# Kernel tuning notes

Hardware: AMD Instinct MI355X
Metric: run time of the kernel (lower is better)

## Reference

```python
"""Hybrid decoder layer (Hymba-style parallel head groups) with two causal token mixers.

Each layer is a single mixer sub-layer with sandwich RMSNorm and adaLN conditioning:
  shift, scale, gate = split(W_ada silu(c) + b_ada)
  h   = RMSNorm_pre(x) * (1 + scale) + shift
  P   = h @ W_in   (one combined projection, columns partitioned among head groups)
  gMLP groups  : u * (tril(W_s) LN(v) + b) within 128-position chunks, times silu(gate_g)
  retention    : multi-scale decayed retention (chunkwise recurrent), GroupNorm, times silu(gate_r)
  y   = RMSNorm_post(concat(gmlp, retention) @ W_out)
  x  <- x + gate * y

Inputs : x (BATCH, SEQ, D_MODEL) f32, c (BATCH, D_MODEL) f32, positions (BATCH, SEQ) int32,
         per-layer parameters stacked along a leading DEPTH axis.
Output : (BATCH, SEQ, D_MODEL).
"""
import jax, jax.numpy as jnp
from jax import lax
import numpy as np

D_MODEL = 1024
BATCH = 16
SEQ = 2048
DEPTH = 1

CHUNK = 128
MIX_WIDTH = D_MODEL
GMLP_WIDTH = MIX_WIDTH // 2
GMLP_GROUP_DIM = 128
N_GMLP_GROUPS = GMLP_WIDTH // GMLP_GROUP_DIM
RET_WIDTH = MIX_WIDTH - GMLP_WIDTH
RET_HEAD_DIM = 128
N_RET_HEADS = RET_WIDTH // RET_HEAD_DIM
ROPE_THETA = 10000.0
EPS = 1e-6
PROJ_SIZES = [GMLP_WIDTH, GMLP_WIDTH, GMLP_WIDTH, RET_WIDTH, RET_WIDTH, RET_WIDTH, RET_WIDTH]
PROJ_WIDTH = sum(PROJ_SIZES)
PROJ_SPLITS = [int(i) for i in np.cumsum(PROJ_SIZES)[:-1]]


def rmsnorm(x, g):
    xf = x.astype(jnp.float32)
    y = xf * lax.rsqrt(jnp.mean(xf * xf, axis=-1, keepdims=True) + EPS)
    return (y * g.astype(jnp.float32)).astype(x.dtype)


def group_layernorm(x, g):
    xf = x.astype(jnp.float32)
    mu = jnp.mean(xf, axis=-1, keepdims=True)
    var = jnp.mean(jnp.square(xf - mu), axis=-1, keepdims=True)
    return ((xf - mu) * lax.rsqrt(var + EPS) * g.astype(jnp.float32)).astype(x.dtype)


def rotary(x, positions):
    half = x.shape[-1] // 2
    inv_freq = 1.0 / (ROPE_THETA ** (jnp.arange(half, dtype=jnp.float32) / half))
    ang = positions.astype(jnp.float32)[..., None] * inv_freq
    cos = jnp.cos(ang)[:, :, None, :].astype(x.dtype)
    sin = jnp.sin(ang)[:, :, None, :].astype(x.dtype)
    x1, x2 = x[..., :half], x[..., half:]
    return jnp.concatenate([x1 * cos - x2 * sin, x2 * cos + x1 * sin], axis=-1)


def gmlp_branch(u, v, gate, ln_g, w_s, b_s):
    B, S, _ = u.shape
    nc = S // CHUNK
    v = v.reshape(B, nc, CHUNK, N_GMLP_GROUPS, GMLP_GROUP_DIM)
    v = group_layernorm(v, ln_g.reshape(N_GMLP_GROUPS, GMLP_GROUP_DIM))
    causal = jnp.tril(jnp.ones((CHUNK, CHUNK), dtype=w_s.dtype))
    ws = w_s * causal[None]
    mixed = jnp.einsum('gts,bnsgd->bntgd', ws, v) + b_s.T[None, None, :, :, None]
    out = u.reshape(B, nc, CHUNK, N_GMLP_GROUPS, GMLP_GROUP_DIM) * mixed
    return out.reshape(B, S, GMLP_WIDTH) * jax.nn.silu(gate)


def retention_branch(q, k, v, gate, positions, gn_g):
    B, S, _ = q.shape
    nc = S // CHUNK
    H, Dh = N_RET_HEADS, RET_HEAD_DIM
    q = rotary(q.reshape(B, S, H, Dh), positions)
    k = rotary(k.reshape(B, S, H, Dh), positions) * (Dh ** -0.5)
    v = v.reshape(B, S, H, Dh)
    q = q.reshape(B, nc, CHUNK, H, Dh)
    k = k.reshape(B, nc, CHUNK, H, Dh)
    v = v.reshape(B, nc, CHUNK, H, Dh)

    log_gamma = jnp.log(1.0 - 2.0 ** (-5.0 - jnp.arange(H, dtype=jnp.float32)))
    idx = jnp.arange(CHUNK, dtype=jnp.float32)
    diff = idx[:, None] - idx[None, :]
    decay_mask = jnp.where(diff[None] >= 0,
                           jnp.exp(jnp.maximum(diff, 0.0)[None] * log_gamma[:, None, None]),
                           0.0)

    scores = jnp.einsum('bnqhd,bnkhd->bnhqk', q, k) * decay_mask[None, None]
    intra = jnp.einsum('bnhqk,bnkhe->bnqhe', scores, v)

    k_decay = jnp.exp((CHUNK - 1.0 - idx)[:, None] * log_gamma[None, :])
    kv_chunk = jnp.einsum('bnkhd,bnkhe,kh->bnhde', k, v, k_decay)
    chunk_decay = jnp.exp(CHUNK * log_gamma)[None, :, None, None]

    def step(state, kv):
        return state * chunk_decay + kv, state

    init = jnp.zeros_like(kv_chunk[:, 0])
    _, states = lax.scan(step, init, jnp.moveaxis(kv_chunk, 1, 0))
    states = jnp.moveaxis(states, 0, 1)

    q_decay = jnp.exp((idx + 1.0)[:, None] * log_gamma[None, :])
    cross = jnp.einsum('bnqhd,bnhde,qh->bnqhe', q, states, q_decay)

    o = (intra + cross).reshape(B, S, H, Dh)
    o = group_layernorm(o, gn_g.reshape(H, Dh)).astype(gate.dtype)
    return o.reshape(B, S, RET_WIDTH) * jax.nn.silu(gate)


def hybrid_layer(x, c, positions, w_ada, b_ada, g_pre, w_in, gmlp_ln_g, gmlp_ws, gmlp_bs,
                 ret_gn_g, w_out, g_post):
    mod = jnp.einsum('bd,de->be', jax.nn.silu(c), w_ada) + b_ada
    shift, scale, gate = jnp.split(mod, 3, axis=-1)
    h = rmsnorm(x, g_pre) * (1.0 + scale[:, None, :]) + shift[:, None, :]
    proj = jnp.einsum('bsd,de->bse', h, w_in)
    gu, gv, gg, rq, rk, rv, rg = jnp.split(proj, PROJ_SPLITS, axis=-1)
    y_gmlp = gmlp_branch(gu, gv, gg, gmlp_ln_g, gmlp_ws, gmlp_bs)
    y_ret = retention_branch(rq, rk, rv, rg, positions, ret_gn_g)
    y = jnp.concatenate([y_gmlp, y_ret], axis=-1)
    y = rmsnorm(jnp.einsum('bsm,md->bsd', y, w_out), g_post)
    return x + gate[:, None, :] * y


def setup_inputs(seed: int = 0) -> dict:
    key = jax.random.key(seed)
    ks = jax.random.split(key, 14)
    f32 = jnp.float32
    x = jax.random.normal(ks[0], (BATCH, SEQ, D_MODEL), f32)
    c = jax.random.normal(ks[1], (BATCH, D_MODEL), f32)
    positions = jnp.broadcast_to(jnp.arange(SEQ, dtype=jnp.int32)[None, :], (BATCH, SEQ))
    w_ada = jax.random.normal(ks[2], (DEPTH, D_MODEL, 3 * D_MODEL), f32) * (0.5 * D_MODEL ** -0.5)
    b_ada = jax.random.normal(ks[3], (DEPTH, 3 * D_MODEL), f32) * 0.02
    g_pre = 1.0 + 0.02 * jax.random.normal(ks[4], (DEPTH, D_MODEL), f32)
    w_in = jax.random.normal(ks[5], (DEPTH, D_MODEL, PROJ_WIDTH), f32) * (D_MODEL ** -0.5)
    gmlp_ln_g = 1.0 + 0.02 * jax.random.normal(ks[6], (DEPTH, GMLP_WIDTH), f32)
    gmlp_ws = jax.random.normal(ks[7], (DEPTH, N_GMLP_GROUPS, CHUNK, CHUNK), f32) * (CHUNK ** -0.5)
    gmlp_bs = 1.0 + 0.02 * jax.random.normal(ks[8], (DEPTH, N_GMLP_GROUPS, CHUNK), f32)
    ret_gn_g = 1.0 + 0.02 * jax.random.normal(ks[9], (DEPTH, RET_WIDTH), f32)
    w_out = jax.random.normal(ks[10], (DEPTH, MIX_WIDTH, D_MODEL), f32) * (MIX_WIDTH ** -0.5)
    g_post = 1.0 + 0.02 * jax.random.normal(ks[11], (DEPTH, D_MODEL), f32)
    return {"x": x, "c": c, "positions": positions, "w_ada": w_ada, "b_ada": b_ada,
            "g_pre": g_pre, "w_in": w_in, "gmlp_ln_g": gmlp_ln_g, "gmlp_ws": gmlp_ws,
            "gmlp_bs": gmlp_bs, "ret_gn_g": ret_gn_g, "w_out": w_out, "g_post": g_post}


def reference(x, c, positions, w_ada, b_ada, g_pre, w_in, gmlp_ln_g, gmlp_ws, gmlp_bs,
              ret_gn_g, w_out, g_post):
    for layer in range(DEPTH):
        x = hybrid_layer(x, c, positions, w_ada[layer], b_ada[layer], g_pre[layer], w_in[layer],
                         gmlp_ln_g[layer], gmlp_ws[layer], gmlp_bs[layer], ret_gn_g[layer],
                         w_out[layer], g_post[layer])
    return x
```

## Files before the change

kernel.hip:

```cpp
#include <hip/hip_runtime.h>
#include <stdint.h>
#include <stdio.h>

typedef __attribute__((ext_vector_type(8))) short bf16x8;
typedef __attribute__((ext_vector_type(4))) float f32x4;
typedef unsigned short u16;
#define DEVFN __device__ __forceinline__
#define NTHREADS 512
#define LAS __attribute__((address_space(3)))

#define OFF_BAR    0ull
#define OFF_MOD    16384ull
#define OFF_WINF   262144ull
#define OFF_WOUTF  7602176ull
#define OFF_WS     9699328ull
#define OFF_H      16777216ull
#define OFF_Y      83886080ull
#define OFF_QD     150994944ull
#define OFF_SG     184549376ull
#define OFF_INTRA  218103808ull
#define OFF_KV     285212672ull
#define OFF_ST     352321536ull
#define OFF_TAB    385875968ull
#define OFF_Z      OFF_H

#define SM_SMALL   139264
#define SM_BARW    147456
#define SM_TOTAL   (147456 + 16)

struct P {
    const float* x; const float* c; const int* pos; const float* w_ada; const float* b_ada; const float* g_pre;
    const float* w_in; const float* ln_g; const float* gws; const float* gbs; const float* gn_g; const float* w_out;
    const float* g_post; float* out; char* ws;
    int ph_lo, ph_hi;
};

DEVFN u16 f2bf(float f) {
    uint32_t u = __float_as_uint(f);
    u += 0x7fffu + ((u >> 16) & 1u);
    return (u16)(u >> 16);
}
DEVFN float bf2f(u16 h) { return __uint_as_float(((uint32_t)h) << 16); }
DEVFN uint32_t pack2(float a, float b) { return (uint32_t)f2bf(a) | ((uint32_t)f2bf(b) << 16); }
DEVFN uint2 pack4(float a, float b, float c, float d) { uint2 r; r.x = pack2(a, b); r.y = pack2(c, d); return r; }
DEVFN float silu(float x) { return x * __builtin_amdgcn_rcpf(1.0f + __expf(-x)); }
DEVFN float swap1(float v) { return __int_as_float(__builtin_amdgcn_update_dpp(0, __float_as_int(v), 0xB1, 0xF, 0xF, true)); }
DEVFN uint32_t pair_pack(float a, float b, int odd) {
    const float recv = swap1(odd ? a : b);
    return odd ? pack2(recv, b) : pack2(a, recv);
}
DEVFN int swz(int row, int chunk) { return row * 256 + ((chunk ^ (row & 15)) << 4); }
DEVFN bf16x8 frag(const char* base, int tile, int ks, int fr, int fq) {
    return *(const bf16x8*)(base + swz(tile * 16 + fr, ks * 4 + fq));
}
DEVFN f32x4 mfma16(bf16x8 a, bf16x8 b, f32x4 c) { return __builtin_amdgcn_mfma_f32_16x16x32_bf16(a, b, c, 0, 0, 0); }

#define XB_TMO      128
#define XB_XCNT(j)  (256  + 64 * (j))
#define XB_XSUB(j)  (1280 + 64 * (j))
#define XB_XGEN(j)  (2304 + 64 * (j))
#define XB_TOP      3328
#define XB_TOPGEN   3392
#define XCD_BAR_WORDS 3456
#define XB_SPIN_CAP (1u << 22)
DEVFN unsigned xb_ld(unsigned* p) { return __hip_atomic_load(p, __ATOMIC_RELAXED, __HIP_MEMORY_SCOPE_AGENT); }
DEVFN unsigned xb_add(unsigned* p, unsigned v) { return __hip_atomic_fetch_add(p, v, __ATOMIC_RELAXED, __HIP_MEMORY_SCOPE_AGENT); }
DEVFN unsigned xb_xcc_id() { return (unsigned)__builtin_amdgcn_s_getreg((3 << 11) | 20) & 0xFu; }
#define XB_SPIN(cond, bar) do { unsigned _sp = 0; while (cond) { __builtin_amdgcn_s_sleep(1); \
    if ((++_sp & 255u) == 0u) { if (xb_ld(&(bar)[XB_TMO])) break; if (_sp > XB_SPIN_CAP) { atomicAdd(&(bar)[XB_TMO], 1u); break; } } } } while (0)
struct XcdBarrier { unsigned* bar; unsigned x; volatile LAS unsigned* st; };
DEVFN XcdBarrier xcd_barrier_post(unsigned* bar, volatile LAS unsigned* st) {
    XcdBarrier b; b.bar = bar; b.x = xb_xcc_id(); b.st = st;
    if (threadIdx.x == 0) (void)xb_add(&bar[XB_XCNT(b.x)], 1u);
    return b;
}
DEVFN void xcd_barrier_complete(unsigned* bar, unsigned x, unsigned& nloc, unsigned& nx) {
    const unsigned G = gridDim.x * gridDim.y * gridDim.z;
    unsigned sum, cnt, mine, sp = 0u;
    for (;;) {
        sum = 0u; cnt = 0u; mine = 0u;
#pragma unroll
        for (unsigned j = 0; j < 16; ++j) { const unsigned c = xb_ld(&bar[XB_XCNT(j)]); sum += c; cnt += (c > 0u) ? 1u : 0u; mine = (j == x) ? c : mine; }
        if (sum == G) break;
        __builtin_amdgcn_s_sleep(1);
        if ((++sp & 255u) == 0u) { if (xb_ld(&bar[XB_TMO])) break; if (sp > XB_SPIN_CAP) { atomicAdd(&bar[XB_TMO], 1u); break; } }
    }
    nloc = mine > 0u ? mine : 1u; nx = cnt > 0u ? cnt : 1u;
}
DEVFN void xcd_barrier(const XcdBarrier& b) {
    asm volatile("s_waitcnt vmcnt(0)" ::: "memory");
    __syncthreads();
    if (threadIdx.x == 0) {
        unsigned* bar = b.bar;
        __builtin_amdgcn_s_waitcnt(0);
        unsigned nloc = b.st[0], nx = b.st[1];
        if (nloc == 0u) { xcd_barrier_complete(bar, b.x, nloc, nx); b.st[0] = nloc; b.st[1] = nx; }
        const unsigned old = xb_add(&bar[XB_XSUB(b.x)], 1u);
        const unsigned gen = old / nloc;
        if (old + 1u == (gen + 1u) * nloc) {
            __builtin_amdgcn_fence(__ATOMIC_RELEASE, "agent");
            asm volatile("s_waitcnt vmcnt(0)" ::: "memory");
            const unsigned og = xb_add(&bar[XB_TOP], 1u);
            const unsigned tg = og / nx;
            if (og + 1u == (tg + 1u) * nx) xb_add(&bar[XB_TOPGEN], 1u);
            else XB_SPIN(xb_ld(&bar[XB_TOPGEN]) == tg, bar);
            __builtin_amdgcn_fence(__ATOMIC_ACQUIRE, "agent");
            xb_add(&bar[XB_XGEN(b.x)], 1u);
            asm volatile("s_waitcnt vmcnt(0)" ::: "memory");
        } else {
            XB_SPIN(xb_ld(&bar[XB_XGEN(b.x)]) == gen, bar);
            __builtin_amdgcn_fence(__ATOMIC_ACQUIRE, "agent");
            asm volatile("s_waitcnt vmcnt(0)" ::: "memory");
        }
    }
    __syncthreads();
}

DEVFN int proj_feature(int j, int w, int nt, int c) {
    if (j < 4) return nt * 512 + j * 128 + w * 16 + c;
    const int hh = j - 4;
    if (w < 4) return (nt < 2 ? 1536 : 2048) + hh * 128 + (nt & 1) * 64 + w * 16 + c;
    if (w < 6) return 2560 + hh * 128 + (w - 4) * 64 + nt * 16 + c;
    return 3072 + hh * 128 + (w - 6) * 64 + nt * 16 + c;
}

DEVFN void phase0(const P& p, char* smem, int bid, int nb) {
    const int tid = threadIdx.x, lane = tid & 63, w = __builtin_amdgcn_readfirstlane(tid >> 6);
    const int N_MOD = 96, N_WIN = 896, N_WOUT = 256, N_WS = 16;
    const int NITEMS = N_MOD + N_WIN + N_WOUT + N_WS;
    for (int it = bid; it < NITEMS; it += nb) {
        if (it < N_MOD) {
            float* sc = (float*)smem;
            float* red = (float*)(smem + 65536);
            __syncthreads();
            for (int i = tid; i < 16384; i += NTHREADS) sc[i] = silu(p.c[i]);
            __syncthreads();
            const int col = tid & 31, kg = tid >> 5, e0 = it * 32;
            float acc[16];
#pragma unroll
            for (int b = 0; b < 16; ++b) acc[b] = 0.f;
#pragma unroll 4
            for (int dd = 0; dd < 64; ++dd) {
                const int d = kg * 64 + dd;
                const float wv = p.w_ada[(size_t)d * 3072 + e0 + col];
#pragma unroll
                for (int b = 0; b < 16; ++b) acc[b] += sc[b * 1024 + d] * wv;
            }
#pragma unroll
            for (int b = 0; b < 16; ++b) red[(kg * 16 + b) * 32 + col] = acc[b];
            __syncthreads();
            {
                const int b = tid >> 5;
                float s = p.b_ada[e0 + col];
#pragma unroll
                for (int k = 0; k < 16; ++k) s += red[(k * 16 + b) * 32 + col];
                ((float*)(p.ws + OFF_MOD))[b * 3072 + e0 + col] = s;
            }
        } else if (it < N_MOD + N_WIN) {
            const int F = (it - N_MOD) * 8 + w;
            int j, ww, ks, nt;
            if (F < 3072) { j = F / 768; int rem = F % 768; ww = rem / 96; int r2 = rem % 96; ks = r2 / 3; nt = r2 % 3; }
            else { int f2 = F - 3072; j = 4 + f2 / 1024; int rem = f2 % 1024; ww = rem / 128; int r2 = rem % 128; ks = r2 / 4; nt = r2 % 4; }
            const int f = proj_feature(j, ww, nt, lane & 15);
            const int k0 = ks * 32 + (lane >> 4) * 8;
            float v[8];
#pragma unroll
            for (int q = 0; q < 8; ++q) v[q] = p.w_in[(size_t)(k0 + q) * 3584 + f];
            uint4 o; o.x = pack2(v[0], v[1]); o.y = pack2(v[2], v[3]); o.z = pack2(v[4], v[5]); o.w = pack2(v[6], v[7]);
            ((uint4*)(p.ws + OFF_WINF))[(size_t)F * 64 + lane] = o;
        } else if (it < N_MOD + N_WIN + N_WOUT) {
            const int F = (it - N_MOD - N_WIN) * 8 + w;
            const int nt = F & 3, ks = (F >> 2) & 31, hw = F >> 7;
            const int n = hw * 64 + nt * 16 + (lane & 15);
            const int k0 = ks * 32 + (lane >> 4) * 8;
            float v[8];
#pragma unroll
            for (int q = 0; q < 8; ++q) v[q] = p.w_out[(size_t)(k0 + q) * 1024 + n];
            uint4 o; o.x = pack2(v[0], v[1]); o.y = pack2(v[2], v[3]); o.z = pack2(v[4], v[5]); o.w = pack2(v[6], v[7]);
            ((uint4*)(p.ws + OFF_WOUTF))[(size_t)F * 64 + lane] = o;
        } else {
            const int base = (it - N_MOD - N_WIN - N_WOUT) * 4096 + tid * 8;
            const int t = (base >> 7) & 127, s0 = base & 127;
            float v[8];
#pragma unroll
            for (int q = 0; q < 8; ++q) v[q] = (s0 + q <= t) ? p.gws[base + q] : 0.f;
            uint4 o; o.x = pack2(v[0], v[1]); o.y = pack2(v[2], v[3]); o.z = pack2(v[4], v[5]); o.w = pack2(v[6], v[7]);
            *(uint4*)((u16*)(p.ws + OFF_WS) + base) = o;
        }
    }
}

DEVFN void phase1(const P& p, int bid, int nb) {
    const int tid = threadIdx.x, lane = tid & 63, w = __builtin_amdgcn_readfirstlane(tid >> 6);
    const float* mod = (const float*)(p.ws + OFF_MOD);
    u16* H = (u16*)(p.ws + OFF_H);
    for (int rg = bid * 8 + w; rg < 2048; rg += nb * 8) {
        const int b = rg >> 7;

        float gs[16], sh[16];
#pragma unroll
        for (int i = 0; i < 4; ++i) {
            const int col = (i * 64 + lane) * 4;
            const float4 g = *(const float4*)(p.g_pre + col);
            const float4 s = *(const float4*)(mod + b * 3072 + 1024 + col);
            const float4 t = *(const float4*)(mod + b * 3072 + col);
            gs[i * 4 + 0] = g.x * (1.f + s.x); gs[i * 4 + 1] = g.y * (1.f + s.y); gs[i * 4 + 2] = g.z * (1.f + s.z); gs[i * 4 + 3] = g.w * (1.f + s.w);
            sh[i * 4 + 0] = t.x; sh[i * 4 + 1] = t.y; sh[i * 4 + 2] = t.z; sh[i * 4 + 3] = t.w;
        }
#pragma unroll 4
        for (int r = 0; r < 16; ++r) {
            const size_t row = (size_t)rg * 16 + r;
            const float4* xr = (const float4*)(p.x + row * 1024);
            float4 v[4];
#pragma unroll
            for (int i = 0; i < 4; ++i) v[i] = xr[i * 64 + lane];
            float ss = 0.f;
#pragma unroll
            for (int i = 0; i < 4; ++i) ss += v[i].x * v[i].x + v[i].y * v[i].y + v[i].z * v[i].z + v[i].w * v[i].w;
#pragma unroll
            for (int m = 32; m >= 1; m >>= 1) ss += __shfl_xor(ss, m);
            const float rs = rsqrtf(ss * (1.0f / 1024.0f) + 1e-6f);
#pragma unroll
            for (int i = 0; i < 4; ++i) {
                const uint2 o = pack4(v[i].x * rs * gs[i * 4 + 0] + sh[i * 4 + 0], v[i].y * rs * gs[i * 4 + 1] + sh[i * 4 + 1],
                                      v[i].z * rs * gs[i * 4 + 2] + sh[i * 4 + 2], v[i].w * rs * gs[i * 4 + 3] + sh[i * 4 + 3]);
                *(uint2*)(H + row * 1024 + (i * 64 + lane) * 4) = o;
            }
        }
    }
}

template <int NT>
DEVFN void gemm_step(const char* An, const char* Bn, const unsigned avo, const unsigned bvo, char* smem, const int cur, const int aw,
                     const int foff0, const int foff1, f32x4 (&acc)[8][NT], const bf16x8 (&bc)[2][NT], bf16x8 (&bn)[2][NT]) {
    const uint4 a0 = *(const uint4*)(An + avo), a1 = *(const uint4*)(An + (avo + 131072u));
#pragma unroll
    for (int ss = 0; ss < 2; ++ss)
#pragma unroll
        for (int nt = 0; nt < NT; ++nt) bn[ss][nt] = *(const bf16x8*)(Bn + (bvo + (unsigned)((ss * NT + nt) * 1024)));
    __builtin_amdgcn_sched_barrier(0);
    {
        bf16x8 x0 = *(const bf16x8*)(smem + cur + foff0), x1 = *(const bf16x8*)(smem + cur + 2048 + foff0);
#pragma unroll
        for (int g = 0; g < 8; ++g) {
            const int ss = g >> 2, m0 = (g & 3) * 2;
            bf16x8 y0 = x0, y1 = x1;
            if (g < 7) {
                const int gn = g + 1, fo = (gn >> 2) ? foff1 : foff0, mn = (gn & 3) * 2;
                y0 = *(const bf16x8*)(smem + cur + mn * 2048 + fo);
                y1 = *(const bf16x8*)(smem + cur + (mn + 1) * 2048 + fo);
            }
            __builtin_amdgcn_sched_barrier(0);
#pragma unroll
            for (int nt = 0; nt < NT; ++nt) {
                acc[m0][nt] = mfma16(x0, bc[ss][nt], acc[m0][nt]);
                acc[m0 + 1][nt] = mfma16(x1, bc[ss][nt], acc[m0 + 1][nt]);
            }
            x0 = y0; x1 = y1;
        }
    }
    __builtin_amdgcn_sched_barrier(0);
    *(uint4*)(smem + (cur ^ 16384) + aw) = a0;
    *(uint4*)(smem + (cur ^ 16384) + aw + 8192) = a1;
    __syncthreads();
}

template <int NT>
DEVFN void gemm_core(const u16* __restrict__ A, const bf16x8* __restrict__ Bf, char* smem, f32x4 (&acc)[8][NT]) {
    int tid_ = threadIdx.x; asm volatile("" : "+v"(tid_));
    const int tid = tid_ & 511, lane = tid & 63;
    const int fr = lane & 15, fq = lane >> 4;
    const int ar = tid >> 3, ac = tid & 7;
    const char* Ab = (const char*)A;
    const char* Bb = (const char*)Bf;
    const unsigned avo = (unsigned)(ar * 2048 + ac * 16);
    const unsigned bvo = (unsigned)(lane * 16);
    const int aw = ar * 128 + ((ac ^ (ar & 7)) << 4);
    const int foff0 = fr * 128 + (((0 + fq) ^ (fr & 7)) << 4);
    const int foff1 = fr * 128 + (((4 + fq) ^ (fr & 7)) << 4);
#pragma unroll
    for (int mt = 0; mt < 8; ++mt)
#pragma unroll
        for (int nt = 0; nt < NT; ++nt) acc[mt][nt] = (f32x4){0.f, 0.f, 0.f, 0.f};
    {
        const uint4 a0 = *(const uint4*)(Ab + avo), a1 = *(const uint4*)(Ab + (avo + 131072u));
        *(uint4*)(smem + aw) = a0;
        *(uint4*)(smem + aw + 8192) = a1;
    }
    bf16x8 b0[2][NT], b1[2][NT];
#pragma unroll
    for (int ss = 0; ss < 2; ++ss)
#pragma unroll
        for (int nt = 0; nt < NT; ++nt) b0[ss][nt] = *(const bf16x8*)(Bb + (bvo + (unsigned)((ss * NT + nt) * 1024)));
    __syncthreads();
#pragma unroll 1
    for (int k2 = 0; k2 < 8; ++k2) {
        const int n1 = 2 * k2 + 1;
        const int n2 = k2 < 7 ? 2 * k2 + 2 : 15;
        gemm_step<NT>(Ab + n1 * 128, Bb + n1 * (2 * NT * 1024), avo, bvo, smem, 0, aw, foff0, foff1, acc, b0, b1);
        gemm_step<NT>(Ab + n2 * 128, Bb + n2 * (2 * NT * 1024), avo, bvo, smem, 16384, aw, foff0, foff1, acc, b1, b0);
    }
}

#define G_VS   0
#define G_VLT  69632
#define G_WS   102400
#define G_Y    0
DEVFN void item_gmlp(const P& p, char* smem, int chunk, int g) {
    int tid_ = threadIdx.x; asm volatile("" : "+v"(tid_)); const int tid = tid_ & 511, lane = tid & 63, w = __builtin_amdgcn_readfirstlane(tid >> 6), fr = lane & 15, fq = lane >> 4;
    float* stats = (float*)(smem + SM_SMALL);
    float* bsv = (float*)(smem + SM_SMALL + 1024);
    if (tid < 128) bsv[tid] = p.gbs[g * 128 + tid];
    f32x4 acc[8][3];
    const u16* A = (const u16*)(p.ws + OFF_H) + (size_t)chunk * 128 * 1024;
    const bf16x8* Bf = (const bf16x8*)(p.ws + OFF_WINF) + ((size_t)g * 768 + w * 96) * 64;
    gemm_core<3>(A, Bf, smem, acc);
    const int d = w * 16 + fr;
    {
        float* VS = (float*)(smem + G_VS);
#pragma unroll
        for (int mt = 0; mt < 8; ++mt)
#pragma unroll
            for (int r = 0; r < 4; ++r) VS[(mt * 16 + fq * 4 + r) * 132 + d] = acc[mt][1][r];
        const uint4* wsg = (const uint4*)((const u16*)(p.ws + OFF_WS) + g * 16384);
#pragma unroll
        for (int i = 0; i < 4; ++i) {
            const int row = (tid >> 4) + 32 * i, ch = tid & 15;
            *(uint4*)(smem + G_WS + swz(row, ch)) = wsg[row * 16 + ch];
        }
    }
    __syncthreads();
    {
        const float* VS = (const float*)(smem + G_VS);
        const int row = tid >> 2, q = tid & 3;
        float v[32];
#pragma unroll
        for (int i = 0; i < 8; ++i) {
            const float4 t4 = *(const float4*)(VS + row * 132 + q * 32 + i * 4);
            v[i * 4 + 0] = t4.x; v[i * 4 + 1] = t4.y; v[i * 4 + 2] = t4.z; v[i * 4 + 3] = t4.w;
        }
        float s = 0.f;
#pragma unroll
        for (int i = 0; i < 32; ++i) s += v[i];
        s += __shfl_xor(s, 1); s += __shfl_xor(s, 2);
        const float mean = s * (1.0f / 128.0f);
        float q2 = 0.f;
#pragma unroll
        for (int i = 0; i < 32; ++i) { const float dv = v[i] - mean; q2 += dv * dv; }
        q2 += __shfl_xor(q2, 1); q2 += __shfl_xor(q2, 2);
        if (q == 0) { stats[row * 2] = mean; stats[row * 2 + 1] = rsqrtf(q2 * (1.0f / 128.0f) + 1e-6f); }
    }
    __syncthreads();
    {
        const float lg = p.ln_g[g * 128 + d];
#pragma unroll
        for (int mt = 0; mt < 8; ++mt) {
            const int s0 = mt * 16 + fq * 4;
            float o[4];
#pragma unroll
            for (int r = 0; r < 4; ++r) {
                const float2 st = *(const float2*)(stats + (s0 + r) * 2);
                o[r] = (acc[mt][1][r] - st.x) * st.y * lg;
            }
            *(uint2*)(smem + G_VLT + swz(d, s0 >> 3) + (s0 & 7) * 2) = pack4(o[0], o[1], o[2], o[3]);
        }
    }
    __syncthreads();
    {
        bf16x8 bv[4];
#pragma unroll
        for (int ks = 0; ks < 4; ++ks) bv[ks] = frag(smem + G_VLT, w, ks, fr, fq);
#pragma unroll
        for (int mt = 0; mt < 8; ++mt) {
            f32x4 m = (f32x4){0.f, 0.f, 0.f, 0.f};
#pragma unroll
            for (int ks = 0; ks < 4; ++ks)
                if (ks * 32 <= mt * 16 + 15) m = mfma16(frag(smem + G_WS, mt, ks, fr, fq), bv[ks], m);
#pragma unroll
            for (int r = 0; r < 4; ++r) {
                const int t = mt * 16 + fq * 4 + r;
                const float o = acc[mt][0][r] * (m[r] + bsv[t]) * silu(acc[mt][2][r]);
                *(u16*)(smem + G_Y + t * 272 + d * 2) = f2bf(o);
            }
        }
    }
    __syncthreads();
    {
        u16* Y = (u16*)(p.ws + OFF_Y) + (size_t)chunk * 128 * 1024 + g * 128;
#pragma unroll
        for (int i = 0; i < 4; ++i) {
            const int row = (tid >> 4) + 32 * i, ch = tid & 15;
            *(uint4*)(Y + (size_t)row * 1024 + ch * 8) = *(const uint4*)(smem + G_Y + row * 272 + ch * 16);
        }
    }
    __syncthreads();
}

#define R_Q   0
#define R_K   32768
#define R_KT  65536
#define R_VT  98304
DEVFN void item_ret(const P& p, char* smem, int chunk, int hh) {
    int tid_ = threadIdx.x; asm volatile("" : "+v"(tid_)); const int tid = tid_ & 511, lane = tid & 63, w = __builtin_amdgcn_readfirstlane(tid >> 6), fr = lane & 15, fq = lane >> 4;
    float* posf = (float*)(smem + SM_SMALL);
    float* kdec = posf + 128;
    float* qdec = posf + 256;
    const float lg = __logf(1.0f - exp2f(-5.0f - (float)hh));
    if (tid < 128) {
        posf[tid] = (float)p.pos[chunk * 128 + tid];
        kdec[tid] = expf((float)(127 - tid) * lg);
        qdec[tid] = expf((float)(tid + 1) * lg);
    }
    f32x4 acc[8][4];
    const u16* A = (const u16*)(p.ws + OFF_H) + (size_t)chunk * 128 * 1024;
    const bf16x8* Bf = (const bf16x8*)(p.ws + OFF_WINF) + ((size_t)3072 + hh * 1024 + w * 128) * 64;
    gemm_core<4>(A, Bf, smem, acc);
    const size_t base = (size_t)(chunk * 4 + hh) * 16384;
    const int odd = fr & 1;
    if (w < 4) {
        const int d = w * 16 + fr, de = d & ~1;
        const float scale = 0.08838834764831845f;
        const float invf = 1.0f / powf(10000.0f, (float)d * (1.0f / 64.0f));
#pragma unroll
        for (int mt = 0; mt < 8; ++mt) {
            float q1r[4], q2r[4], k1r[4], k2r[4];
#pragma unroll
            for (int r = 0; r < 4; ++r) {
                const float rev = (posf[mt * 16 + fq * 4 + r] * invf) * 0.15915494309189535f;
                const float frv = rev - floorf(rev);
                const float cs = __builtin_amdgcn_cosf(frv), sn = __builtin_amdgcn_sinf(frv);
                const float q1 = acc[mt][0][r], q2 = acc[mt][1][r], k1 = acc[mt][2][r], k2 = acc[mt][3][r];
                q1r[r] = q1 * cs - q2 * sn; q2r[r] = q2 * cs + q1 * sn;
                k1r[r] = (k1 * cs - k2 * sn) * scale; k2r[r] = (k2 * cs + k1 * sn) * scale;
            }
            const int t0 = mt * 16 + fq * 4;
            const float4 kd = *(const float4*)(kdec + t0);
            *(uint2*)(smem + R_KT + swz(d, t0 >> 3) + (t0 & 7) * 2) = pack4(k1r[0] * kd.x, k1r[1] * kd.y, k1r[2] * kd.z, k1r[3] * kd.w);
            *(uint2*)(smem + R_KT + swz(d + 64, t0 >> 3) + (t0 & 7) * 2) = pack4(k2r[0] * kd.x, k2r[1] * kd.y, k2r[2] * kd.z, k2r[3] * kd.w);
#pragma unroll
            for (int rp = 0; rp < 2; ++rp) {
                const int tr = t0 + rp * 2 + odd;
                *(uint32_t*)(smem + R_Q + swz(tr, de >> 3) + (de & 7) * 2) = pair_pack(q1r[rp * 2], q1r[rp * 2 + 1], odd);
                *(uint32_t*)(smem + R_Q + swz(tr, (de + 64) >> 3) + (de & 7) * 2) = pair_pack(q2r[rp * 2], q2r[rp * 2 + 1], odd);
                *(uint32_t*)(smem + R_K + swz(tr, de >> 3) + (de & 7) * 2) = pair_pack(k1r[rp * 2], k1r[rp * 2 + 1], odd);
                *(uint32_t*)(smem + R_K + swz(tr, (de + 64) >> 3) + (de & 7) * 2) = pair_pack(k2r[rp * 2], k2r[rp * 2 + 1], odd);
            }
        }
    } else if (w < 6) {
#pragma unroll
        for (int mt = 0; mt < 8; ++mt)
#pragma unroll
            for (int nt = 0; nt < 4; ++nt) {
                const int e = (w - 4) * 64 + nt * 16 + fr, t0 = mt * 16 + fq * 4;
                *(uint2*)(smem + R_VT + swz(e, t0 >> 3) + (t0 & 7) * 2) = pack4(acc[mt][nt][0], acc[mt][nt][1], acc[mt][nt][2], acc[mt][nt][3]);
            }
    } else {
        char* sgb = (char*)((u16*)(p.ws + OFF_SG) + base + (w - 6) * 64);
        const unsigned lo = (unsigned)((fq * 4 + odd) * 256 + (fr & ~1) * 2);
#pragma unroll
        for (int mt = 0; mt < 8; ++mt) {
            char* sgm = sgb + mt * 4096;
#pragma unroll
            for (int nt = 0; nt < 4; ++nt)
#pragma unroll
                for (int rp = 0; rp < 2; ++rp)
                    *(uint32_t*)(sgm + (lo + (unsigned)(rp * 512 + nt * 32))) = pair_pack(silu(acc[mt][nt][rp * 2]), silu(acc[mt][nt][rp * 2 + 1]), odd);
        }
    }
    __syncthreads();
    {
        u16* qd = (u16*)(p.ws + OFF_QD) + base;
#pragma unroll
        for (int i = 0; i < 4; ++i) {
            const int row = (tid >> 4) + 32 * i, ch = tid & 15;
            const uint4 v = *(const uint4*)(smem + R_Q + swz(row, ch));
            const float f = qdec[row];
            uint4 o;
            o.x = pack2(bf2f((u16)(v.x & 0xffff)) * f, bf2f((u16)(v.x >> 16)) * f);
            o.y = pack2(bf2f((u16)(v.y & 0xffff)) * f, bf2f((u16)(v.y >> 16)) * f);
            o.z = pack2(bf2f((u16)(v.z & 0xffff)) * f, bf2f((u16)(v.z >> 16)) * f);
            o.w = pack2(bf2f((u16)(v.w & 0xffff)) * f, bf2f((u16)(v.w >> 16)) * f);
            *(uint4*)(qd + row * 128 + ch * 8) = o;
        }
        f32x4 kv[8];
#pragma unroll
        for (int nt = 0; nt < 8; ++nt) kv[nt] = (f32x4){0.f, 0.f, 0.f, 0.f};
#pragma unroll
        for (int ks = 0; ks < 4; ++ks) {
            const bf16x8 af = frag(smem + R_VT, w, ks, fr, fq);
#pragma unroll
            for (int nt = 0; nt < 8; ++nt) kv[nt] = mfma16(af, frag(smem + R_KT, nt, ks, fr, fq), kv[nt]);
        }
        char* kvb = (char*)((u16*)(p.ws + OFF_KV) + base + w * 2048);
        const unsigned lo = (unsigned)((fq * 4 + odd) * 256 + (fr & ~1) * 2);
#pragma unroll
        for (int nt = 0; nt < 8; ++nt)
#pragma unroll
            for (int rp = 0; rp < 2; ++rp)
                *(uint32_t*)(kvb + (lo + (unsigned)(rp * 512 + nt * 32))) = pair_pack(kv[nt][rp * 2], kv[nt][rp * 2 + 1], odd);
    }
    __syncthreads();
    {
        f32x4 sa[8];
#pragma unroll
        for (int nt = 0; nt < 8; ++nt) sa[nt] = (f32x4){0.f, 0.f, 0.f, 0.f};
        bf16x8 ka[4];
#pragma unroll
        for (int ks = 0; ks < 4; ++ks) ka[ks] = frag(smem + R_K, w, ks, fr, fq);
#pragma unroll
        for (int nt = 0; nt < 8; ++nt)
            if (nt >= w) {
#pragma unroll
                for (int ks = 0; ks < 4; ++ks) sa[nt] = mfma16(ka[ks], frag(smem + R_Q, nt, ks, fr, fq), sa[nt]);
            }
#pragma unroll
        for (int nt = 0; nt < 8; ++nt) {
            const int t = nt * 16 + fr, s0 = w * 16 + fq * 4;
            float o[4];
#pragma unroll
            for (int r = 0; r < 4; ++r) {
                const int s = s0 + r;
                o[r] = (t >= s) ? sa[nt][r] * __expf((float)(t - s) * lg) : 0.f;
            }
            *(uint2*)(smem + R_KT + swz(t, s0 >> 3) + (s0 & 7) * 2) = pack4(o[0], o[1], o[2], o[3]);
        }
    }
    __syncthreads();
    {
        f32x4 ia[8];
#pragma unroll
        for (int nt = 0; nt < 8; ++nt) ia[nt] = (f32x4){0.f, 0.f, 0.f, 0.f};
#pragma unroll
        for (int ks = 0; ks < 4; ++ks)
            if (ks * 32 <= w * 16 + 15) {
                const bf16x8 af = frag(smem + R_KT, w, ks, fr, fq);
#pragma unroll
                for (int nt = 0; nt < 8; ++nt) ia[nt] = mfma16(af, frag(smem + R_VT, nt, ks, fr, fq), ia[nt]);
            }
        char* igb = (char*)((u16*)(p.ws + OFF_INTRA) + base + w * 2048);
        const unsigned lo = (unsigned)((fq * 4 + odd) * 256 + (fr & ~1) * 2);
#pragma unroll
        for (int nt = 0; nt < 8; ++nt)
#pragma unroll
            for (int rp = 0; rp < 2; ++rp)
                *(uint32_t*)(igb + (lo + (unsigned)(rp * 512 + nt * 32))) = pair_pack(ia[nt][rp * 2], ia[nt][rp * 2 + 1], odd);
    }
    __syncthreads();
}

DEVFN void phase2(const P& p, char* smem, int bid, int nb) {
    for (int it = bid; it < 2048; it += nb) {
        const int j = it >> 8, chunk = it & 255;
        if (j < 4) item_gmlp(p, smem, chunk, j);
        else item_ret(p, smem, chunk, j - 4);
    }
}

DEVFN void phase3(const P& p, int bid, int nb) {
    const u16* KV = (const u16*)(p.ws + OFF_KV);
    u16* ST = (u16*)(p.ws + OFF_ST);
    for (int i = bid * NTHREADS + threadIdx.x; i < 262144; i += nb * NTHREADS) {
        const int bh = i >> 12, b = bh >> 2, h = bh & 3, off = (i & 4095) * 4;
        const float lg = __logf(1.0f - exp2f(-5.0f - (float)h));
        const float cd = expf(128.0f * lg);
        uint2 kv[15];
#pragma unroll
        for (int n = 0; n < 15; ++n) kv[n] = *(const uint2*)(KV + (size_t)((b * 16 + n) * 4 + h) * 16384 + off);
        float4 st = make_float4(0.f, 0.f, 0.f, 0.f);
#pragma unroll
        for (int n = 0; n < 16; ++n) {
            *(uint2*)(ST + (size_t)((b * 16 + n) * 4 + h) * 16384 + off) = pack4(st.x, st.y, st.z, st.w);
            if (n < 15) {
                st.x = st.x * cd + bf2f((u16)(kv[n].x & 0xffff)); st.y = st.y * cd + bf2f((u16)(kv[n].x >> 16));
                st.z = st.z * cd + bf2f((u16)(kv[n].y & 0xffff)); st.w = st.w * cd + bf2f((u16)(kv[n].y >> 16));
            }
        }
    }
}

DEVFN void phase45(const P& p, char* smem, int bid, int nb) {
    for (int chunk = bid; chunk < 256; chunk += nb) {
        int tid_ = threadIdx.x; asm volatile("" : "+v"(tid_));
        const int tid = tid_ & 511, lane = tid & 63, w = __builtin_amdgcn_readfirstlane(tid >> 6), fr = lane & 15, fq = lane >> 4;
        const int b = chunk >> 4, odd = fr & 1;
        u16* Yg = (u16*)(p.ws + OFF_Y) + (size_t)chunk * 128 * 1024;
        {
            char* igs = smem + 32768 + w * 13056;
            char* sgs = igs + 4352;
            char* ys = igs + 8704;
            const unsigned so = (unsigned)((tid >> 4) * 256 + (tid & 15) * 16);
            const unsigned wo = (unsigned)((w * 16 + (lane >> 4)) * 256 + (lane & 15) * 16);
            const unsigned qo = (unsigned)((w * 16 + fr) * 256 + fq * 16);
            uint4 stR0, stR1, stR2, stR3, igR0, igR1, igR2, igR3, sgR0, sgR1, sgR2, sgR3;
            bf16x8 qa0, qa1, qa2, qa3;
#define P4_LOADS(HB) { \
                const char* stg = p.ws + OFF_ST + (HB); const char* igg = p.ws + OFF_INTRA + (HB); const char* sgg = p.ws + OFF_SG + (HB); const char* qdg = p.ws + OFF_QD + (HB); \
                stR0 = *(const uint4*)(stg + so); stR1 = *(const uint4*)(stg + (so + 8192u)); stR2 = *(const uint4*)(stg + (so + 16384u)); stR3 = *(const uint4*)(stg + (so + 24576u)); \
                igR0 = *(const uint4*)(igg + wo); igR1 = *(const uint4*)(igg + (wo + 1024u)); igR2 = *(const uint4*)(igg + (wo + 2048u)); igR3 = *(const uint4*)(igg + (wo + 3072u)); \
                sgR0 = *(const uint4*)(sgg + wo); sgR1 = *(const uint4*)(sgg + (wo + 1024u)); sgR2 = *(const uint4*)(sgg + (wo + 2048u)); sgR3 = *(const uint4*)(sgg + (wo + 3072u)); \
                qa0 = *(const bf16x8*)(qdg + qo); qa1 = *(const bf16x8*)(qdg + (qo + 64u)); qa2 = *(const bf16x8*)(qdg + (qo + 128u)); qa3 = *(const bf16x8*)(qdg + (qo + 192u)); }
            P4_LOADS((size_t)(chunk * 4) * 32768)
#pragma unroll
            for (int hh = 0; hh < 4; ++hh) {
                {
                    const int sr = tid >> 4, sc = tid & 15, wr = lane >> 4, wc = (lane & 15) * 16;
                    *(uint4*)(smem + swz(sr, sc)) = stR0; *(uint4*)(smem + swz(sr + 32, sc)) = stR1;
                    *(uint4*)(smem + swz(sr + 64, sc)) = stR2; *(uint4*)(smem + swz(sr + 96, sc)) = stR3;
                    *(uint4*)(igs + wr * 272 + wc) = igR0; *(uint4*)(igs + (wr + 4) * 272 + wc) = igR1;
                    *(uint4*)(igs + (wr + 8) * 272 + wc) = igR2; *(uint4*)(igs + (wr + 12) * 272 + wc) = igR3;
                    *(uint4*)(sgs + wr * 272 + wc) = sgR0; *(uint4*)(sgs + (wr + 4) * 272 + wc) = sgR1;
                    *(uint4*)(sgs + (wr + 8) * 272 + wc) = sgR2; *(uint4*)(sgs + (wr + 12) * 272 + wc) = sgR3;
                }
                __syncthreads();
                bf16x8 qc[4];
                qc[0] = qa0; qc[1] = qa1; qc[2] = qa2; qc[3] = qa3;
                P4_LOADS((size_t)(chunk * 4 + (hh < 3 ? hh + 1 : 3)) * 32768)
                f32x4 o[8];
#pragma unroll
                for (int nt = 0; nt < 8; ++nt) {
                    o[nt] = (f32x4){0.f, 0.f, 0.f, 0.f};
#pragma unroll
                    for (int ks = 0; ks < 4; ++ks) o[nt] = mfma16(qc[ks], frag(smem, nt, ks, fr, fq), o[nt]);
                }
#pragma unroll
                for (int nt = 0; nt < 8; ++nt)
#pragma unroll
                    for (int r = 0; r < 4; ++r) o[nt][r] += bf2f(*(const u16*)(igs + (fq * 4 + r) * 272 + (nt * 16 + fr) * 2));
                float gng[8];
#pragma unroll
                for (int nt = 0; nt < 8; ++nt) gng[nt] = p.gn_g[hh * 128 + nt * 16 + fr];
#pragma unroll
                for (int rp = 0; rp < 2; ++rp) {
                    float yv[2][8];
#pragma unroll
                    for (int r2 = 0; r2 < 2; ++r2) {
                        const int r = rp * 2 + r2;
                        float s = 0.f;
#pragma unroll
                        for (int nt = 0; nt < 8; ++nt) s += o[nt][r];
                        s += __shfl_xor(s, 1); s += __shfl_xor(s, 2); s += __shfl_xor(s, 4); s += __shfl_xor(s, 8);
                        const float mean = s * (1.0f / 128.0f);
                        float q2 = 0.f;
#pragma unroll
                        for (int nt = 0; nt < 8; ++nt) { const float dv = o[nt][r] - mean; q2 += dv * dv; }
                        q2 += __shfl_xor(q2, 1); q2 += __shfl_xor(q2, 2); q2 += __shfl_xor(q2, 4); q2 += __shfl_xor(q2, 8);
                        const float rstd = rsqrtf(q2 * (1.0f / 128.0f) + 1e-6f);
#pragma unroll
                        for (int nt = 0; nt < 8; ++nt) {
                            const float gv = bf2f(*(const u16*)(sgs + (fq * 4 + r) * 272 + (nt * 16 + fr) * 2));
                            yv[r2][nt] = (o[nt][r] - mean) * rstd * gng[nt] * gv;
                        }
                    }
#pragma unroll
                    for (int nt = 0; nt < 8; ++nt)
                        *(uint32_t*)(ys + (fq * 4 + rp * 2 + odd) * 272 + (nt * 16 + (fr & ~1)) * 2) = pair_pack(yv[0][nt], yv[1][nt], odd);
                }
                asm volatile("s_waitcnt lgkmcnt(0)" ::: "memory");
                char* yo = (char*)(Yg + (size_t)(w * 16) * 1024 + 512 + hh * 128);
#pragma unroll
                for (int i = 0; i < 4; ++i) {
                    const int row = (lane >> 4) + 4 * i, ch = lane & 15;
                    *(uint4*)(yo + (unsigned)(row * 2048 + ch * 16)) = *(const uint4*)(ys + row * 272 + ch * 16);
                }
                __syncthreads();
            }
        }
        __threadfence_block();
        __syncthreads();
        float* part = (float*)(smem + SM_SMALL);
        float* rsv = (float*)(smem + 65536);
        f32x4 acc[8][4];
        char* outb = (char*)(p.out + (size_t)chunk * 128 * 1024 + w * 64);
        const char* xb = (const char*)(p.x + (size_t)chunk * 128 * 1024 + w * 64);
        const unsigned oo = (unsigned)(fq * 16384 + fr * 4);
        u16* Zg = (u16*)(p.ws + OFF_Z) + (size_t)chunk * 128 * 512;
#define ROWSQ(HF) \
        _Pragma("unroll") for (int mt = 0; mt < 8; ++mt) \
        _Pragma("unroll") for (int r = 0; r < 4; ++r) { \
            float s = 0.f; \
            _Pragma("unroll") for (int nt = 0; nt < 4; ++nt) s += acc[mt][nt][r] * acc[mt][nt][r]; \
            s += __shfl_xor(s, 1); s += __shfl_xor(s, 2); s += __shfl_xor(s, 4); s += __shfl_xor(s, 8); \
            if (fr == 0) part[((HF) * 8 + w) * 128 + mt * 16 + fq * 4 + r] = s; \
        }
        {
            const bf16x8* Bf = (const bf16x8*)(p.ws + OFF_WOUTF) + ((size_t)(0 * 8 + w) * 128) * 64;
            gemm_core<4>(Yg, Bf, smem, acc);
            ROWSQ(0)
            char* zb = (char*)(Zg + w * 64);
            const unsigned zo = (unsigned)((fq * 4 + odd) * 1024 + (fr & ~1) * 2);
#pragma unroll
            for (int mt = 0; mt < 8; ++mt) {
                char* zm = zb + mt * 16384;
#pragma unroll
                for (int nt = 0; nt < 4; ++nt)
#pragma unroll
                    for (int rp = 0; rp < 2; ++rp)
                        *(uint32_t*)(zm + (zo + (unsigned)(rp * 2048 + nt * 32))) = pair_pack(acc[mt][nt][rp * 2], acc[mt][nt][rp * 2 + 1], odd);
            }
        }
        {
            const bf16x8* Bf = (const bf16x8*)(p.ws + OFF_WOUTF) + ((size_t)(1 * 8 + w) * 128) * 64;
            gemm_core<4>(Yg, Bf, smem, acc);
            ROWSQ(1)
        }
        __syncthreads();
        if (tid < 128) {
            float s = 0.f;
#pragma unroll
            for (int k = 0; k < 16; ++k) s += part[k * 128 + tid];
            rsv[tid] = rsqrtf(s * (1.0f / 1024.0f) + 1e-6f);
        }
        __syncthreads();
        const float* gate = (const float*)(p.ws + OFF_MOD) + b * 3072 + 2048;
        {
            float gg[4];
#pragma unroll
            for (int nt = 0; nt < 4; ++nt) { const int col = 512 + w * 64 + nt * 16 + fr; gg[nt] = gate[col] * p.g_post[col]; }
#pragma unroll
            for (int mt = 0; mt < 8; ++mt)
#pragma unroll
                for (int r = 0; r < 4; ++r) {
                    const float rs = rsv[mt * 16 + fq * 4 + r];
                    char* ob = outb + (mt * 16 + r) * 4096 + 2048;
                    const char* xr = xb + (mt * 16 + r) * 4096 + 2048;
#pragma unroll
                    for (int nt = 0; nt < 4; ++nt)
                        *(float*)(ob + (oo + (unsigned)(nt * 64))) = *(const float*)(xr + (oo + (unsigned)(nt * 64))) + gg[nt] * acc[mt][nt][r] * rs;
                }
        }
        {
            const int c8 = (tid & 63) * 8, r0 = tid >> 6;
            float gq[8];
            {
                const float4 g0 = *(const float4*)(gate + c8), g1 = *(const float4*)(gate + c8 + 4);
                const float4 p0 = *(const float4*)(p.g_post + c8), p1 = *(const float4*)(p.g_post + c8 + 4);
                gq[0] = g0.x * p0.x; gq[1] = g0.y * p0.y; gq[2] = g0.z * p0.z; gq[3] = g0.w * p0.w;
                gq[4] = g1.x * p1.x; gq[5] = g1.y * p1.y; gq[6] = g1.z * p1.z; gq[7] = g1.w * p1.w;
            }
            char* ob = (char*)(p.out + (size_t)chunk * 128 * 1024);
            const char* xr = (const char*)(p.x + (size_t)chunk * 128 * 1024);
            const char* zr = (const char*)Zg;
            const unsigned vo = (unsigned)(r0 * 4096 + c8 * 4), vz = (unsigned)(r0 * 1024 + c8 * 2);
#pragma unroll 4
            for (int i = 0; i < 16; ++i) {
                const uint4 z = *(const uint4*)(zr + (vz + (unsigned)(i * 8192)));
                const float4 x0 = *(const float4*)(xr + (vo + (unsigned)(i * 32768)));
                const float4 x1 = *(const float4*)(xr + (vo + (unsigned)(i * 32768 + 16)));
                const float rs = rsv[i * 8 + r0];
                float4 o0, o1;
                o0.x = x0.x + gq[0] * bf2f((u16)(z.x & 0xffff)) * rs; o0.y = x0.y + gq[1] * bf2f((u16)(z.x >> 16)) * rs;
                o0.z = x0.z + gq[2] * bf2f((u16)(z.y & 0xffff)) * rs; o0.w = x0.w + gq[3] * bf2f((u16)(z.y >> 16)) * rs;
                o1.x = x1.x + gq[4] * bf2f((u16)(z.z & 0xffff)) * rs; o1.y = x1.y + gq[5] * bf2f((u16)(z.z >> 16)) * rs;
                o1.z = x1.z + gq[6] * bf2f((u16)(z.w & 0xffff)) * rs; o1.w = x1.w + gq[7] * bf2f((u16)(z.w >> 16)) * rs;
                *(float4*)(ob + (vo + (unsigned)(i * 32768))) = o0;
                *(float4*)(ob + (vo + (unsigned)(i * 32768 + 16))) = o1;
            }
        }
        __syncthreads();
    }
}

#ifndef N_LAUNCHES
#define N_LAUNCHES 1
#endif

#if N_LAUNCHES == 1
__global__ void __launch_bounds__(NTHREADS) fwd(P p) {
    __shared__ __attribute__((aligned(16))) char smem[SM_TOTAL];
    const int bid = blockIdx.x, nb = gridDim.x;
    if (threadIdx.x == 0) *(uint4*)(smem + SM_BARW) = make_uint4(0u, 0u, 0u, 0u);
    __syncthreads();
    XcdBarrier xb = xcd_barrier_post((unsigned*)(p.ws + OFF_BAR), (volatile LAS unsigned*)(smem + SM_BARW));
#ifndef REP0
#define REP0 1
#define REP1 1
#define REP2 1
#define REP3 1
#define REP4 1
#endif
#pragma unroll 1
    for (int i = 0; i < REP0; ++i) phase0(p, smem, bid, nb);
    xcd_barrier(xb);
#pragma unroll 1
    for (int i = 0; i < REP1; ++i) phase1(p, bid, nb);
    xcd_barrier(xb);
#pragma unroll 1
    for (int i = 0; i < REP2; ++i) phase2(p, smem, bid, nb);
    xcd_barrier(xb);
#pragma unroll 1
    for (int i = 0; i < REP3; ++i) phase3(p, bid, nb);
    xcd_barrier(xb);
#pragma unroll 1
    for (int i = 0; i < REP4; ++i) phase45(p, smem, bid, nb);
}
#else
__global__ void __launch_bounds__(NTHREADS) k_phase0(P p) { __shared__ __attribute__((aligned(16))) char smem[SM_TOTAL]; phase0(p, smem, blockIdx.x, gridDim.x); }
__global__ void __launch_bounds__(NTHREADS) k_phase1(P p) { phase1(p, blockIdx.x, gridDim.x); }
__global__ void __launch_bounds__(NTHREADS) k_phase2(P p) { __shared__ __attribute__((aligned(16))) char smem[SM_TOTAL]; phase2(p, smem, blockIdx.x, gridDim.x); }
__global__ void __launch_bounds__(NTHREADS) k_phase3(P p) { phase3(p, blockIdx.x, gridDim.x); }
__global__ void __launch_bounds__(NTHREADS) k_phase45(P p) { __shared__ __attribute__((aligned(16))) char smem[SM_TOTAL]; phase45(p, smem, blockIdx.x, gridDim.x); }
#endif

extern "C" void kernel_launch(void* const* d_in, const int* in_sizes, int n_in, void* d_out, int out_size, void* d_ws, size_t ws_size,
                              hipStream_t stream) {
    P p{};
    p.x = (const float*)d_in[0]; p.c = (const float*)d_in[1]; p.pos = (const int*)d_in[2]; p.w_ada = (const float*)d_in[3];
    p.b_ada = (const float*)d_in[4]; p.g_pre = (const float*)d_in[5]; p.w_in = (const float*)d_in[6]; p.ln_g = (const float*)d_in[7];
    p.gws = (const float*)d_in[8]; p.gbs = (const float*)d_in[9]; p.gn_g = (const float*)d_in[10]; p.w_out = (const float*)d_in[11];
    p.g_post = (const float*)d_in[12]; p.out = (float*)d_out; p.ws = (char*)d_ws;
    p.ph_lo = 0; p.ph_hi = 5;
    const int grid = 256;
#if N_LAUNCHES == 1
    (void)hipMemsetAsync((char*)d_ws + OFF_BAR, 0, XCD_BAR_WORDS * 4, stream);
    void* args[] = {&p};
    hipError_t e = hipLaunchCooperativeKernel((const void*)fwd, dim3(grid), dim3(NTHREADS), args, 0, stream);
    if (e != hipSuccess) fprintf(stderr, "cooperative launch failed: %s\n", hipGetErrorString(e));
#else
    hipLaunchKernelGGL(k_phase0, dim3(grid), dim3(NTHREADS), 0, stream, p);
    hipLaunchKernelGGL(k_phase1, dim3(grid), dim3(NTHREADS), 0, stream, p);
    hipLaunchKernelGGL(k_phase2, dim3(grid), dim3(NTHREADS), 0, stream, p);
    hipLaunchKernelGGL(k_phase3, dim3(grid), dim3(NTHREADS), 0, stream, p);
    hipLaunchKernelGGL(k_phase45, dim3(grid), dim3(NTHREADS), 0, stream, p);
#endif
}
```

Baseline: 754.1 us.

## Split adaLN GEMM over K with atomics, deepen A prefetch, merge retention stages

The adaLN modulation GEMM is split across eight K-slices, giving more work items with less redundant silu loading, and the partial sums are combined with atomicAdd into a buffer that is now zeroed by the memset. The GEMM main loop prefetches A tiles one step further ahead in registers. Retention projection output is remapped so every wave handles Q/K/V/gate uniformly, and the KV and score MFMAs are fused into one pass that removes a barrier. Further changes: __syncthreads is replaced by a lighter lgkmcnt+s_barrier, shuffle reductions become DPP reductions, bf16 conversion uses the native cast, and workspace offsets are rearranged. This adds float-atomic nondeterminism and leaves correctness dependent on the bespoke barrier and new layout.

```diff
diff --git a/kernel.hip b/kernel.hip
--- a/kernel.hip
+++ b/kernel.hip
@@ -20,9 +20,9 @@
 #define OFF_SG     184549376ull
 #define OFF_INTRA  218103808ull
 #define OFF_KV     285212672ull
-#define OFF_ST     352321536ull
+#define OFF_ST     OFF_H
 #define OFF_TAB    385875968ull
-#define OFF_Z      OFF_H
+#define OFF_Z      (OFF_H + 33554432ull)
 
 #define SM_SMALL   139264
 #define SM_BARW    147456
@@ -35,15 +35,16 @@
     int ph_lo, ph_hi;
 };
 
-DEVFN u16 f2bf(float f) {
-    uint32_t u = __float_as_uint(f);
-    u += 0x7fffu + ((u >> 16) & 1u);
-    return (u16)(u >> 16);
-}
+typedef __attribute__((ext_vector_type(2))) __bf16 bf2_t;
+DEVFN u16 f2bf(float f) { return __builtin_bit_cast(u16, (__bf16)f); }
 DEVFN float bf2f(u16 h) { return __uint_as_float(((uint32_t)h) << 16); }
-DEVFN uint32_t pack2(float a, float b) { return (uint32_t)f2bf(a) | ((uint32_t)f2bf(b) << 16); }
+DEVFN uint32_t pack2(float a, float b) { bf2_t v = {(__bf16)a, (__bf16)b}; return __builtin_bit_cast(uint32_t, v); }
+DEVFN void lds_barrier() { asm volatile("s_waitcnt lgkmcnt(0)\n\ts_barrier" ::: "memory"); }
 DEVFN uint2 pack4(float a, float b, float c, float d) { uint2 r; r.x = pack2(a, b); r.y = pack2(c, d); return r; }
 DEVFN float silu(float x) { return x * __builtin_amdgcn_rcpf(1.0f + __expf(-x)); }
+template <int CTRL> DEVFN float dppf(float v) { return __int_as_float(__builtin_amdgcn_update_dpp(0, __float_as_int(v), CTRL, 0xF, 0xF, true)); }
+DEVFN float red16(float v) { v += dppf<0x128>(v); v += dppf<0x124>(v); v += dppf<0x4E>(v); v += dppf<0xB1>(v); return v; }
+DEVFN float red4(float v) { v += dppf<0x4E>(v); v += dppf<0xB1>(v); return v; }
 DEVFN float swap1(float v) { return __int_as_float(__builtin_amdgcn_update_dpp(0, __float_as_int(v), 0xB1, 0xF, 0xF, true)); }
 DEVFN uint32_t pair_pack(float a, float b, int odd) {
     const float recv = swap1(odd ? a : b);
@@ -119,42 +120,44 @@
 DEVFN int proj_feature(int j, int w, int nt, int c) {
     if (j < 4) return nt * 512 + j * 128 + w * 16 + c;
     const int hh = j - 4;
-    if (w < 4) return (nt < 2 ? 1536 : 2048) + hh * 128 + (nt & 1) * 64 + w * 16 + c;
-    if (w < 6) return 2560 + hh * 128 + (w - 4) * 64 + nt * 16 + c;
-    return 3072 + hh * 128 + (w - 6) * 64 + nt * 16 + c;
+    if (nt < 2) return (c < 8 ? 1536 : 2048) + hh * 128 + nt * 64 + w * 8 + (c & 7);
+    if (nt == 2) return 2560 + hh * 128 + w * 16 + c;
+    return 3072 + hh * 128 + w * 16 + c;
 }
 
 DEVFN void phase0(const P& p, char* smem, int bid, int nb) {
     const int tid = threadIdx.x, lane = tid & 63, w = __builtin_amdgcn_readfirstlane(tid >> 6);
-    const int N_MOD = 96, N_WIN = 896, N_WOUT = 256, N_WS = 16;
+    const int N_MOD = 768, N_WIN = 896, N_WOUT = 256, N_WS = 16;
     const int NITEMS = N_MOD + N_WIN + N_WOUT + N_WS;
     for (int it = bid; it < NITEMS; it += nb) {
         if (it < N_MOD) {
             float* sc = (float*)smem;
             float* red = (float*)(smem + 65536);
-            __syncthreads();
-            for (int i = tid; i < 16384; i += NTHREADS) sc[i] = silu(p.c[i]);
-            __syncthreads();
-            const int col = tid & 31, kg = tid >> 5, e0 = it * 32;
+            const int cg = it >> 3, ksp = it & 7, e0 = cg * 32, d0 = ksp * 128;
+            lds_barrier();
+            for (int i = tid; i < 2048; i += NTHREADS) sc[i] = silu(p.c[(i >> 7) * 1024 + d0 + (i & 127)]);
+            lds_barrier();
+            const int col = tid & 31, kg = tid >> 5;
+            float wv[8];
+#pragma unroll
+            for (int q = 0; q < 8; ++q) wv[q] = p.w_ada[(size_t)(d0 + kg * 8 + q) * 3072 + e0 + col];
             float acc[16];
 #pragma unroll
-            for (int b = 0; b < 16; ++b) acc[b] = 0.f;
-#pragma unroll 4
-            for (int dd = 0; dd < 64; ++dd) {
-                const int d = kg * 64 + dd;
-                const float wv = p.w_ada[(size_t)d * 3072 + e0 + col];
-#pragma unroll
-                for (int b = 0; b < 16; ++b) acc[b] += sc[b * 1024 + d] * wv;
+            for (int b = 0; b < 16; ++b) {
+                float a = 0.f;
+#pragma unroll
+                for (int q = 0; q < 8; ++q) a += sc[b * 128 + kg * 8 + q] * wv[q];
+                acc[b] = a;
             }
 #pragma unroll
             for (int b = 0; b < 16; ++b) red[(kg * 16 + b) * 32 + col] = acc[b];
-            __syncthreads();
+            lds_barrier();
             {
                 const int b = tid >> 5;
-                float s = p.b_ada[e0 + col];
+                float s = (ksp == 0) ? p.b_ada[e0 + col] : 0.f;
 #pragma unroll
                 for (int k = 0; k < 16; ++k) s += red[(k * 16 + b) * 32 + col];
-                ((float*)(p.ws + OFF_MOD))[b * 3072 + e0 + col] = s;
+                atomicAdd((float*)(p.ws + OFF_MOD) + b * 3072 + e0 + col, s);
             }
         } else if (it < N_MOD + N_WIN) {
             const int F = (it - N_MOD) * 8 + w;
@@ -232,8 +235,9 @@
 
 template <int NT>
 DEVFN void gemm_step(const char* An, const char* Bn, const unsigned avo, const unsigned bvo, char* smem, const int cur, const int aw,
-                     const int foff0, const int foff1, f32x4 (&acc)[8][NT], const bf16x8 (&bc)[2][NT], bf16x8 (&bn)[2][NT]) {
-    const uint4 a0 = *(const uint4*)(An + avo), a1 = *(const uint4*)(An + (avo + 131072u));
+                     const int foff0, const int foff1, f32x4 (&acc)[8][NT], const bf16x8 (&bc)[2][NT], bf16x8 (&bn)[2][NT],
+                     const uint4& w0, const uint4& w1, uint4& l0, uint4& l1) {
+    l0 = *(const uint4*)(An + avo); l1 = *(const uint4*)(An + (avo + 131072u));
 #pragma unroll
     for (int ss = 0; ss < 2; ++ss)
 #pragma unroll
@@ -260,9 +264,9 @@
         }
     }
     __builtin_amdgcn_sched_barrier(0);
-    *(uint4*)(smem + (cur ^ 16384) + aw) = a0;
-    *(uint4*)(smem + (cur ^ 16384) + aw + 8192) = a1;
-    __syncthreads();
+    *(uint4*)(smem + (cur ^ 16384) + aw) = w0;
+    *(uint4*)(smem + (cur ^ 16384) + aw + 8192) = w1;
+    lds_barrier();
 }
 
 template <int NT>
@@ -282,8 +286,10 @@
     for (int mt = 0; mt < 8; ++mt)
 #pragma unroll
         for (int nt = 0; nt < NT; ++nt) acc[mt][nt] = (f32x4){0.f, 0.f, 0.f, 0.f};
+    uint4 ra0, ra1, rb0, rb1;
     {
         const uint4 a0 = *(const uint4*)(Ab + avo), a1 = *(const uint4*)(Ab + (avo + 131072u));
+        rb0 = *(const uint4*)(Ab + 128 + avo); rb1 = *(const uint4*)(Ab + 128 + (avo + 131072u));
         *(uint4*)(smem + aw) = a0;
         *(uint4*)(smem + aw + 8192) = a1;
     }
@@ -292,13 +298,14 @@
     for (int ss = 0; ss < 2; ++ss)
 #pragma unroll
         for (int nt = 0; nt < NT; ++nt) b0[ss][nt] = *(const bf16x8*)(Bb + (bvo + (unsigned)((ss * NT + nt) * 1024)));
-    __syncthreads();
+    lds_barrier();
 #pragma unroll 1
     for (int k2 = 0; k2 < 8; ++k2) {
         const int n1 = 2 * k2 + 1;
         const int n2 = k2 < 7 ? 2 * k2 + 2 : 15;
-        gemm_step<NT>(Ab + n1 * 128, Bb + n1 * (2 * NT * 1024), avo, bvo, smem, 0, aw, foff0, foff1, acc, b0, b1);
-        gemm_step<NT>(Ab + n2 * 128, Bb + n2 * (2 * NT * 1024), avo, bvo, smem, 16384, aw, foff0, foff1, acc, b1, b0);
+        const int n3 = k2 < 7 ? 2 * k2 + 3 : 15;
+        gemm_step<NT>(Ab + n2 * 128, Bb + n1 * (2 * NT * 1024), avo, bvo, smem, 0, aw, foff0, foff1, acc, b0, b1, rb0, rb1, ra0, ra1);
+        gemm_step<NT>(Ab + n3 * 128, Bb + n2 * (2 * NT * 1024), avo, bvo, smem, 16384, aw, foff0, foff1, acc, b1, b0, ra0, ra1, rb0, rb1);
     }
 }
 
@@ -329,7 +336,7 @@
             *(uint4*)(smem + G_WS + swz(row, ch)) = wsg[row * 16 + ch];
         }
     }
-    __syncthreads();
+    lds_barrier();
     {
         const float* VS = (const float*)(smem + G_VS);
         const int row = tid >> 2, q = tid & 3;
@@ -342,15 +349,15 @@
         float s = 0.f;
 #pragma unroll
         for (int i = 0; i < 32; ++i) s += v[i];
-        s += __shfl_xor(s, 1); s += __shfl_xor(s, 2);
+        s = red4(s);
         const float mean = s * (1.0f / 128.0f);
         float q2 = 0.f;
 #pragma unroll
         for (int i = 0; i < 32; ++i) { const float dv = v[i] - mean; q2 += dv * dv; }
-        q2 += __shfl_xor(q2, 1); q2 += __shfl_xor(q2, 2);
+        q2 = red4(q2);
         if (q == 0) { stats[row * 2] = mean; stats[row * 2 + 1] = rsqrtf(q2 * (1.0f / 128.0f) + 1e-6f); }
     }
-    __syncthreads();
+    lds_barrier();
     {
         const float lg = p.ln_g[g * 128 + d];
 #pragma unroll
@@ -365,7 +372,7 @@
             *(uint2*)(smem + G_VLT + swz(d, s0 >> 3) + (s0 & 7) * 2) = pack4(o[0], o[1], o[2], o[3]);
         }
     }
-    __syncthreads();
+    lds_barrier();
     {
         bf16x8 bv[4];
 #pragma unroll
@@ -384,7 +391,7 @@
             }
         }
     }
-    __syncthreads();
+    lds_barrier();
     {
         u16* Y = (u16*)(p.ws + OFF_Y) + (size_t)chunk * 128 * 1024 + g * 128;
 #pragma unroll
@@ -393,7 +400,7 @@
             *(uint4*)(Y + (size_t)row * 1024 + ch * 8) = *(const uint4*)(smem + G_Y + row * 272 + ch * 16);
         }
     }
-    __syncthreads();
+    lds_barrier();
 }
 
 #define R_Q   0
@@ -417,57 +424,45 @@
     gemm_core<4>(A, Bf, smem, acc);
     const size_t base = (size_t)(chunk * 4 + hh) * 16384;
     const int odd = fr & 1;
-    if (w < 4) {
-        const int d = w * 16 + fr, de = d & ~1;
-        const float scale = 0.08838834764831845f;
+    {
+        const int isk = fr >> 3, d = w * 8 + (fr & 7), de = d & ~1;
+        const float scale = isk ? 0.08838834764831845f : 1.0f;
         const float invf = 1.0f / powf(10000.0f, (float)d * (1.0f / 64.0f));
+        char* RX = smem + (isk ? R_K : R_Q);
+        const int e = w * 16 + fr;
+        char* sgb = (char*)((u16*)(p.ws + OFF_SG) + base + w * 16);
+        const unsigned lo = (unsigned)((fq * 4 + odd) * 256 + (fr & ~1) * 2);
 #pragma unroll
         for (int mt = 0; mt < 8; ++mt) {
-            float q1r[4], q2r[4], k1r[4], k2r[4];
+            const int t0 = mt * 16 + fq * 4;
+            float r1[4], r2[4];
 #pragma unroll
             for (int r = 0; r < 4; ++r) {
-                const float rev = (posf[mt * 16 + fq * 4 + r] * invf) * 0.15915494309189535f;
+                const float rev = (posf[t0 + r] * invf) * 0.15915494309189535f;
                 const float frv = rev - floorf(rev);
-                const float cs = __builtin_amdgcn_cosf(frv), sn = __builtin_amdgcn_sinf(frv);
-                const float q1 = acc[mt][0][r], q2 = acc[mt][1][r], k1 = acc[mt][2][r], k2 = acc[mt][3][r];
-                q1r[r] = q1 * cs - q2 * sn; q2r[r] = q2 * cs + q1 * sn;
-                k1r[r] = (k1 * cs - k2 * sn) * scale; k2r[r] = (k2 * cs + k1 * sn) * scale;
-            }
-            const int t0 = mt * 16 + fq * 4;
-            const float4 kd = *(const float4*)(kdec + t0);
-            *(uint2*)(smem + R_KT + swz(d, t0 >> 3) + (t0 & 7) * 2) = pack4(k1r[0] * kd.x, k1r[1] * kd.y, k1r[2] * kd.z, k1r[3] * kd.w);
-            *(uint2*)(smem + R_KT + swz(d + 64, t0 >> 3) + (t0 & 7) * 2) = pack4(k2r[0] * kd.x, k2r[1] * kd.y, k2r[2] * kd.z, k2r[3] * kd.w);
+                const float cs = __builtin_amdgcn_cosf(frv) * scale, sn = __builtin_amdgcn_sinf(frv) * scale;
+                const float x1 = acc[mt][0][r], x2 = acc[mt][1][r];
+                r1[r] = x1 * cs - x2 * sn; r2[r] = x2 * cs + x1 * sn;
+            }
+            if (isk) {
+                const float4 kd = *(const float4*)(kdec + t0);
+                *(uint2*)(smem + R_KT + swz(d, t0 >> 3) + (t0 & 7) * 2) = pack4(r1[0] * kd.x, r1[1] * kd.y, r1[2] * kd.z, r1[3] * kd.w);
+                *(uint2*)(smem + R_KT + swz(d + 64, t0 >> 3) + (t0 & 7) * 2) = pack4(r2[0] * kd.x, r2[1] * kd.y, r2[2] * kd.z, r2[3] * kd.w);
+            }
 #pragma unroll
             for (int rp = 0; rp < 2; ++rp) {
                 const int tr = t0 + rp * 2 + odd;
-                *(uint32_t*)(smem + R_Q + swz(tr, de >> 3) + (de & 7) * 2) = pair_pack(q1r[rp * 2], q1r[rp * 2 + 1], odd);
-                *(uint32_t*)(smem + R_Q + swz(tr, (de + 64) >> 3) + (de & 7) * 2) = pair_pack(q2r[rp * 2], q2r[rp * 2 + 1], odd);
-                *(uint32_t*)(smem + R_K + swz(tr, de >> 3) + (de & 7) * 2) = pair_pack(k1r[rp * 2], k1r[rp * 2 + 1], odd);
-                *(uint32_t*)(smem + R_K + swz(tr, (de + 64) >> 3) + (de & 7) * 2) = pair_pack(k2r[rp * 2], k2r[rp * 2 + 1], odd);
-            }
-        }
-    } else if (w < 6) {
-#pragma unroll
-        for (int mt = 0; mt < 8; ++mt)
-#pragma unroll
-            for (int nt = 0; nt < 4; ++nt) {
-                const int e = (w - 4) * 64 + nt * 16 + fr, t0 = mt * 16 + fq * 4;
-                *(uint2*)(smem + R_VT + swz(e, t0 >> 3) + (t0 & 7) * 2) = pack4(acc[mt][nt][0], acc[mt][nt][1], acc[mt][nt][2], acc[mt][nt][3]);
-            }
-    } else {
-        char* sgb = (char*)((u16*)(p.ws + OFF_SG) + base + (w - 6) * 64);
-        const unsigned lo = (unsigned)((fq * 4 + odd) * 256 + (fr & ~1) * 2);
-#pragma unroll
-        for (int mt = 0; mt < 8; ++mt) {
-            char* sgm = sgb + mt * 4096;
-#pragma unroll
-            for (int nt = 0; nt < 4; ++nt)
-#pragma unroll
-                for (int rp = 0; rp < 2; ++rp)
-                    *(uint32_t*)(sgm + (lo + (unsigned)(rp * 512 + nt * 32))) = pair_pack(silu(acc[mt][nt][rp * 2]), silu(acc[mt][nt][rp * 2 + 1]), odd);
-        }
-    }
-    __syncthreads();
+                *(uint32_t*)(RX + swz(tr, de >> 3) + (de & 7) * 2) = pair_pack(r1[rp * 2], r1[rp * 2 + 1], odd);
+                *(uint32_t*)(RX + swz(tr, (de + 64) >> 3) + (de & 7) * 2) = pair_pack(r2[rp * 2], r2[rp * 2 + 1], odd);
+            }
+            *(uint2*)(smem + R_VT + swz(e, t0 >> 3) + (t0 & 7) * 2) = pack4(acc[mt][2][0], acc[mt][2][1], acc[mt][2][2], acc[mt][2][3]);
+#pragma unroll
+            for (int rp = 0; rp < 2; ++rp)
+                *(uint32_t*)(sgb + (lo + (unsigned)(mt * 4096 + rp * 512))) = pair_pack(silu(acc[mt][3][rp * 2]), silu(acc[mt][3][rp * 2 + 1]), odd);
+        }
+    }
+    lds_barrier();
+    uint2 sreg[8];
     {
         u16* qd = (u16*)(p.ws + OFF_QD) + base;
 #pragma unroll
@@ -482,14 +477,18 @@
             o.w = pack2(bf2f((u16)(v.w & 0xffff)) * f, bf2f((u16)(v.w >> 16)) * f);
             *(uint4*)(qd + row * 128 + ch * 8) = o;
         }
-        f32x4 kv[8];
-#pragma unroll
-        for (int nt = 0; nt < 8; ++nt) kv[nt] = (f32x4){0.f, 0.f, 0.f, 0.f};
+        f32x4 kv[8], sa[8];
+#pragma unroll
+        for (int nt = 0; nt < 8; ++nt) { kv[nt] = (f32x4){0.f, 0.f, 0.f, 0.f}; sa[nt] = (f32x4){0.f, 0.f, 0.f, 0.f}; }
 #pragma unroll
         for (int ks = 0; ks < 4; ++ks) {
-            const bf16x8 af = frag(smem + R_VT, w, ks, fr, fq);
-#pragma unroll
-            for (int nt = 0; nt < 8; ++nt) kv[nt] = mfma16(af, frag(smem + R_KT, nt, ks, fr, fq), kv[nt]);
+            const bf16x8 av = frag(smem + R_VT, w, ks, fr, fq);
+            const bf16x8 ak = frag(smem + R_K, w, ks, fr, fq);
+#pragma unroll
+            for (int nt = 0; nt < 8; ++nt) {
+                kv[nt] = mfma16(av, frag(smem + R_KT, nt, ks, fr, fq), kv[nt]);
+                if (nt >= w) sa[nt] = mfma16(ak, frag(smem + R_Q, nt, ks, fr, fq), sa[nt]);
+            }
         }
         char* kvb = (char*)((u16*)(p.ws + OFF_KV) + base + w * 2048);
         const unsigned lo = (unsigned)((fq * 4 + odd) * 256 + (fr & ~1) * 2);
@@ -498,21 +497,6 @@
 #pragma unroll
             for (int rp = 0; rp < 2; ++rp)
                 *(uint32_t*)(kvb + (lo + (unsigned)(rp * 512 + nt * 32))) = pair_pack(kv[nt][rp * 2], kv[nt][rp * 2 + 1], odd);
-    }
-    __syncthreads();
-    {
-        f32x4 sa[8];
-#pragma unroll
-        for (int nt = 0; nt < 8; ++nt) sa[nt] = (f32x4){0.f, 0.f, 0.f, 0.f};
-        bf16x8 ka[4];
-#pragma unroll
-        for (int ks = 0; ks < 4; ++ks) ka[ks] = frag(smem + R_K, w, ks, fr, fq);
-#pragma unroll
-        for (int nt = 0; nt < 8; ++nt)
-            if (nt >= w) {
-#pragma unroll
-                for (int ks = 0; ks < 4; ++ks) sa[nt] = mfma16(ka[ks], frag(smem + R_Q, nt, ks, fr, fq), sa[nt]);
-            }
 #pragma unroll
         for (int nt = 0; nt < 8; ++nt) {
             const int t = nt * 16 + fr, s0 = w * 16 + fq * 4;
@@ -522,10 +506,16 @@
                 const int s = s0 + r;
                 o[r] = (t >= s) ? sa[nt][r] * __expf((float)(t - s) * lg) : 0.f;
             }
-            *(uint2*)(smem + R_KT + swz(t, s0 >> 3) + (s0 & 7) * 2) = pack4(o[0], o[1], o[2], o[3]);
-        }
-    }
-    __syncthreads();
+            sreg[nt] = pack4(o[0], o[1], o[2], o[3]);
+        }
+    }
+    lds_barrier();
+    {
+        const int s0 = w * 16 + fq * 4;
+#pragma unroll
+        for (int nt = 0; nt < 8; ++nt) *(uint2*)(smem + R_KT + swz(nt * 16 + fr, s0 >> 3) + (s0 & 7) * 2) = sreg[nt];
+    }
+    lds_barrier();
     {
         f32x4 ia[8];
 #pragma unroll
@@ -545,7 +535,7 @@
             for (int rp = 0; rp < 2; ++rp)
                 *(uint32_t*)(igb + (lo + (unsigned)(rp * 512 + nt * 32))) = pair_pack(ia[nt][rp * 2], ia[nt][rp * 2 + 1], odd);
     }
-    __syncthreads();
+    lds_barrier();
 }
 
 DEVFN void phase2(const P& p, char* smem, int bid, int nb) {
@@ -611,7 +601,7 @@
                     *(uint4*)(sgs + wr * 272 + wc) = sgR0; *(uint4*)(sgs + (wr + 4) * 272 + wc) = sgR1;
                     *(uint4*)(sgs + (wr + 8) * 272 + wc) = sgR2; *(uint4*)(sgs + (wr + 12) * 272 + wc) = sgR3;
                 }
-                __syncthreads();
+                lds_barrier();
                 bf16x8 qc[4];
                 qc[0] = qa0; qc[1] = qa1; qc[2] = qa2; qc[3] = qa3;
                 P4_LOADS((size_t)(chunk * 4 + (hh < 3 ? hh + 1 : 3)) * 32768)
@@ -638,12 +628,12 @@
                         float s = 0.f;
 #pragma unroll
                         for (int nt = 0; nt < 8; ++nt) s += o[nt][r];
-                        s += __shfl_xor(s, 1); s += __shfl_xor(s, 2); s += __shfl_xor(s, 4); s += __shfl_xor(s, 8);
+                        s = red16(s);
                         const float mean = s * (1.0f / 128.0f);
                         float q2 = 0.f;
 #pragma unroll
                         for (int nt = 0; nt < 8; ++nt) { const float dv = o[nt][r] - mean; q2 += dv * dv; }
-                        q2 += __shfl_xor(q2, 1); q2 += __shfl_xor(q2, 2); q2 += __shfl_xor(q2, 4); q2 += __shfl_xor(q2, 8);
+                        q2 = red16(q2);
                         const float rstd = rsqrtf(q2 * (1.0f / 128.0f) + 1e-6f);
 #pragma unroll
                         for (int nt = 0; nt < 8; ++nt) {
@@ -662,7 +652,7 @@
                     const int row = (lane >> 4) + 4 * i, ch = lane & 15;
                     *(uint4*)(yo + (unsigned)(row * 2048 + ch * 16)) = *(const uint4*)(ys + row * 272 + ch * 16);
                 }
-                __syncthreads();
+                lds_barrier();
             }
         }
         __threadfence_block();
@@ -679,7 +669,7 @@
         _Pragma("unroll") for (int r = 0; r < 4; ++r) { \
             float s = 0.f; \
             _Pragma("unroll") for (int nt = 0; nt < 4; ++nt) s += acc[mt][nt][r] * acc[mt][nt][r]; \
-            s += __shfl_xor(s, 1); s += __shfl_xor(s, 2); s += __shfl_xor(s, 4); s += __shfl_xor(s, 8); \
+            s = red16(s); \
             if (fr == 0) part[((HF) * 8 + w) * 128 + mt * 16 + fq * 4 + r] = s; \
         }
         {
@@ -710,7 +700,7 @@
             for (int k = 0; k < 16; ++k) s += part[k * 128 + tid];
             rsv[tid] = rsqrtf(s * (1.0f / 1024.0f) + 1e-6f);
         }
-        __syncthreads();
+        lds_barrier();
         const float* gate = (const float*)(p.ws + OFF_MOD) + b * 3072 + 2048;
         {
             float gg[4];
@@ -756,7 +746,7 @@
                 *(float4*)(ob + (vo + (unsigned)(i * 32768 + 16))) = o1;
             }
         }
-        __syncthreads();
+        lds_barrier();
     }
 }
 
@@ -811,7 +801,7 @@
     p.ph_lo = 0; p.ph_hi = 5;
     const int grid = 256;
 #if N_LAUNCHES == 1
-    (void)hipMemsetAsync((char*)d_ws + OFF_BAR, 0, XCD_BAR_WORDS * 4, stream);
+    (void)hipMemsetAsync((char*)d_ws + OFF_BAR, 0, OFF_MOD + 16 * 3072 * 4, stream);
     void* args[] = {&p};
     hipError_t e = hipLaunchCooperativeKernel((const void*)fwd, dim3(grid), dim3(NTHREADS), args, 0, stream);
     if (e != hipSuccess) fprintf(stderr, "cooperative launch failed: %s\n", hipGetErrorString(e));
```

New measurement: 687.7 us. -8.8%, faster.
